# Kernel optimization log

Hardware: AMD Instinct MI355X
Metric: run time of the kernel (lower is better)

Reference implementation:

```python
import math
import jax
import jax.numpy as jnp
from jax import lax

D_MODEL = 1024
BATCH = 8
SEQ = 8192
DEPTH = 2

GRID_W = 64
CTX_LEN = 256
GDN_HEADS = 8
GDN_DK = 128
GDN_DV = 128
GDN_QK = GDN_HEADS * GDN_DK
GDN_V = GDN_HEADS * GDN_DV
GDN_QKV = 2 * GDN_QK + GDN_V
SSM_INNER = 2 * D_MODEL
SSM_HEAD_DIM = 64
SSM_HEADS = SSM_INNER // SSM_HEAD_DIM
SSM_GROUPS = 8
SSM_HPG = SSM_HEADS // SSM_GROUPS
SSM_STATE = 128
SSM_GN = SSM_GROUPS * SSM_STATE
SSM_XBC = SSM_INNER + 2 * SSM_GN
CONV_K = 5
CHUNK = 64
D_FF = 4 * D_MODEL
DEEPNORM_ALPHA = (2 * DEPTH) ** 0.25
DEEPNORM_BETA = (8 * DEPTH) ** -0.25
LN_EPS = 1e-5
NORM_EPS = 1e-6
IN_SPLITS = (GDN_QKV, GDN_V, 2 * GDN_HEADS, 2 * GDN_HEADS, SSM_INNER, SSM_XBC, 2 * SSM_HEADS, D_MODEL, D_MODEL)
IN_DIM = sum(IN_SPLITS)


def split_cols(t):
    pts, acc = [], 0
    for s in IN_SPLITS[:-1]:
        acc += s
        pts.append(acc)
    return jnp.split(t, pts, axis=-1)


def layer_norm(t, g, b):
    tf = t.astype(jnp.float32)
    mu = jnp.mean(tf, -1, keepdims=True)
    var = jnp.mean(jnp.square(tf - mu), -1, keepdims=True)
    return ((tf - mu) * lax.rsqrt(var + LN_EPS)).astype(t.dtype) * g + b


def l2norm(t):
    return t * lax.rsqrt(jnp.sum(t * t, -1, keepdims=True) + NORM_EPS)


def dwconv(t, w):
    pad = w.shape[0] // 2
    L = t.shape[-2]
    tp = jnp.pad(t, [(0, 0)] * (t.ndim - 2) + [(pad, pad), (0, 0)])
    out = tp[..., 0:L, :] * w[0]
    for j in range(1, w.shape[0]):
        out = out + tp[..., j:j + L, :] * w[j]
    return out


def chunk_front(t, axis):
    n = t.shape[axis] // CHUNK
    t = t.reshape(t.shape[:axis] + (n, CHUNK) + t.shape[axis + 1:])
    return jnp.moveaxis(t, axis, 0)


def unchunk(t, axis):
    t = jnp.moveaxis(t, 0, axis)
    return t.reshape(t.shape[:axis] + (-1,) + t.shape[axis + 2:])


def mlp(h, w1, b1, w2, b2):
    return jnp.square(jax.nn.relu(h @ w1 + b1)) @ w2 + b2


def gdn_prep(qkv, a_raw, b_raw, A_log, dt_bias):
    Bsz, L, _ = qkv.shape
    qkv = qkv.astype(jnp.float32)

    def heads(t, d):
        return t.reshape(Bsz, L, GDN_HEADS, d).transpose(0, 2, 1, 3)

    q = l2norm(heads(qkv[..., :GDN_QK], GDN_DK)) * GDN_DK ** -0.5
    k = l2norm(heads(qkv[..., GDN_QK:2 * GDN_QK], GDN_DK))
    v = heads(qkv[..., 2 * GDN_QK:], GDN_DV)
    a = a_raw.astype(jnp.float32).reshape(Bsz, L, 2, GDN_HEADS)
    bt = b_raw.astype(jnp.float32).reshape(Bsz, L, 2, GDN_HEADS)
    g = (-jnp.exp(A_log.astype(jnp.float32)) * jax.nn.softplus(a + dt_bias.astype(jnp.float32))).transpose(2, 0, 3, 1)
    beta = jax.nn.sigmoid(bt).transpose(2, 0, 3, 1)
    return q, k, v, g, beta


def gdn_chunk_scan(q, k, v, g, beta, S0, with_out):
    strict = jnp.tril(jnp.ones((CHUNK, CHUNK), bool), -1)
    incl = jnp.tril(jnp.ones((CHUNK, CHUNK), bool))
    eye = jnp.eye(CHUNK, dtype=jnp.float32)
    xs = (chunk_front(q, 2), chunk_front(k, 2), chunk_front(v, 2), chunk_front(g, 2), chunk_front(beta, 2))

    def step(S, inp):
        qc, kc, vc, gc, bc = inp
        gcum = jnp.cumsum(gc, axis=-1)
        glast = gcum[..., -1:]
        diff = gcum[..., :, None] - gcum[..., None, :]
        kk = jnp.einsum('bhid,bhjd->bhij', kc, kc)
        a_mat = jnp.where(strict, bc[..., :, None] * kk * jnp.exp(jnp.where(strict, diff, 0.0)), 0.0)
        rhs = jnp.concatenate([(bc * jnp.exp(gcum))[..., None] * kc, bc[..., None] * vc], axis=-1)
        wu = lax.linalg.triangular_solve(eye + a_mat, rhs, left_side=True, lower=True, unit_diagonal=True)
        w_blk, u_blk = wu[..., :GDN_DK], wu[..., GDN_DK:]
        v_new = u_blk - jnp.einsum('bhck,bhkv->bhcv', w_blk, S)
        S_next = jnp.exp(glast)[..., None] * S + jnp.einsum('bhck,bhcv->bhkv', kc * jnp.exp(glast - gcum)[..., None], v_new)
        if not with_out:
            return S_next, None
        qk = jnp.where(incl, jnp.einsum('bhid,bhjd->bhij', qc, kc) * jnp.exp(jnp.where(incl, diff, 0.0)), 0.0)
        o = jnp.einsum('bhck,bhkv->bhcv', qc * jnp.exp(gcum)[..., None], S) + jnp.einsum('bhij,bhjv->bhiv', qk, v_new)
        return S_next, o

    S_final, o = lax.scan(step, S0, xs)
    return S_final, (unchunk(o, 2) if with_out else None)


def gdn_bidir(lat, ctx, with_ctx_out):
    q, k, v, g, beta = lat
    qc, kc, vc, gc, bc = ctx
    S0 = jnp.zeros((q.shape[0], GDN_HEADS, GDN_DK, GDN_DV), jnp.float32)
    f = lambda t: jnp.flip(t, axis=2)
    s_f, oc_f = gdn_chunk_scan(qc, kc, vc, gc[0], bc[0], S0, with_ctx_out)
    s_b, oc_b = gdn_chunk_scan(f(qc), f(kc), f(vc), f(gc[1]), f(bc[1]), S0, with_ctx_out)
    _, o_f = gdn_chunk_scan(q, k, v, g[0], beta[0], s_f, True)
    _, o_b = gdn_chunk_scan(f(q), f(k), f(v), f(g[1]), f(beta[1]), s_b, True)
    o = o_f + f(o_b)
    o_c = (oc_f + f(oc_b)) if with_ctx_out else None
    return o, o_c


def gdn_gated_norm(o, gate, w):
    o = jnp.swapaxes(o, 1, 2)
    o = o * lax.rsqrt(jnp.mean(o * o, -1, keepdims=True) + NORM_EPS)
    Bsz, L = o.shape[:2]
    return (o.astype(gate.dtype) * w * jax.nn.silu(gate.reshape(Bsz, L, GDN_HEADS, GDN_DV))).reshape(Bsz, L, GDN_V)


def ssm_prep(xbc, dt_raw, A_log, dt_bias):
    Bsz, L, _ = xbc.shape
    xbc = xbc.astype(jnp.float32)
    xs = xbc[..., :SSM_INNER].reshape(Bsz, L, SSM_GROUPS, SSM_HPG, SSM_HEAD_DIM)
    Bm = xbc[..., SSM_INNER:SSM_INNER + SSM_GN].reshape(Bsz, L, SSM_GROUPS, SSM_STATE)
    Cm = xbc[..., SSM_INNER + SSM_GN:].reshape(Bsz, L, SSM_GROUPS, SSM_STATE)
    dt = jax.nn.softplus(dt_raw.astype(jnp.float32).reshape(Bsz, L, 2, SSM_HEADS) + dt_bias.astype(jnp.float32))
    dt = jnp.moveaxis(dt, 2, 0).reshape(2, Bsz, L, SSM_GROUPS, SSM_HPG)
    a_neg = -jnp.exp(A_log.astype(jnp.float32)).reshape(2, SSM_GROUPS, SSM_HPG)
    return xs, dt, a_neg, Bm, Cm


def ssd_chunk_scan(x, dt, a_neg, Bm, Cm, S0, with_out):
    incl = jnp.tril(jnp.ones((CHUNK, CHUNK), bool))
    xs = (chunk_front(x * dt[..., None], 1), chunk_front(dt * a_neg, 1), chunk_front(Bm, 1), chunk_front(Cm, 1))

    def step(S, inp):
        xdt, la, bc, cc = inp
        gcum = jnp.cumsum(la, axis=1)
        glast = gcum[:, -1]
        S_next = jnp.exp(glast)[..., None, None] * S + jnp.einsum('bcgn,bcgh,bcghp->bghnp', bc, jnp.exp(glast[:, None] - gcum), xdt)
        if not with_out:
            return S_next, None
        gt = jnp.moveaxis(gcum, 1, -1)
        diff = gt[..., :, None] - gt[..., None, :]
        decay = jnp.where(incl, jnp.exp(jnp.where(incl, diff, 0.0)), 0.0)
        cb = jnp.einsum('bign,bjgn->bgij', cc, bc)
        y = jnp.einsum('bgij,bghij,bjghp->bighp', cb, decay, xdt) + jnp.einsum('bign,bigh,bghnp->bighp', cc, jnp.exp(gcum), S)
        return S_next, y

    S_final, y = lax.scan(step, S0, xs)
    return S_final, (unchunk(y, 1) if with_out else None)


def ssd_bidir(lat, ctx, a_neg, D_skip, with_ctx_out):
    x, dt, Bm, Cm = lat
    xc, dtc, Bc, Cc = ctx
    S0 = jnp.zeros((x.shape[0], SSM_GROUPS, SSM_HPG, SSM_STATE, SSM_HEAD_DIM), jnp.float32)
    f = lambda t: jnp.flip(t, axis=1)
    d = D_skip.astype(jnp.float32).reshape(SSM_GROUPS, SSM_HPG, 1)
    s_f, yc_f = ssd_chunk_scan(xc, dtc[0], a_neg[0], Bc, Cc, S0, with_ctx_out)
    s_b, yc_b = ssd_chunk_scan(f(xc), f(dtc[1]), a_neg[1], f(Bc), f(Cc), S0, with_ctx_out)
    _, y_f = ssd_chunk_scan(x, dt[0], a_neg[0], Bm, Cm, s_f, True)
    _, y_b = ssd_chunk_scan(f(x), f(dt[1]), a_neg[1], f(Bm), f(Cm), s_b, True)
    y = y_f + f(y_b) + d * x
    y_c = (yc_f + f(yc_b) + d * xc) if with_ctx_out else None
    return y, y_c


def ssm_gated_norm(y, z, w):
    t = y * jax.nn.silu(z.astype(jnp.float32))
    shp = t.shape
    t = t.reshape(shp[:-1] + (SSM_GROUPS, -1))
    t = t * lax.rsqrt(jnp.mean(t * t, -1, keepdims=True) + NORM_EPS)
    return t.reshape(shp).astype(z.dtype) * w


def raster_to_cols_grid(t, rows):
    Bsz, L, C = t.shape
    return t.reshape(Bsz, rows, GRID_W, C).transpose(0, 2, 1, 3)


def cols_to_raster(t, rows):
    Bsz, L, C = t.shape
    return t.reshape(Bsz, GRID_W, rows, C).transpose(0, 2, 1, 3).reshape(Bsz, L, C)


def mixer(h, hc, rows, w_in, gdn_conv_w, gdn_A_log, gdn_dt_bias, gdn_norm_w,
          ssm_conv_w, ssm_conv_b, ssm_A_log, ssm_dt_bias, ssm_D, ssm_norm_w,
          w_proj_gdn, w_proj_ssm, w_out, with_ctx_out):
    Bsz, L, _ = h.shape
    qkv, gout, a_raw, b_raw, z, xbc, dt_raw, gate_a, gate_b = split_cols(h @ w_in)
    qkv_c, gout_c, a_c, b_c, z_c, xbc_c, dt_c, gate_ac, gate_bc = split_cols(hc @ w_in)

    qkv = jax.nn.silu(dwconv(qkv.reshape(Bsz, rows, GRID_W, GDN_QKV), gdn_conv_w).reshape(Bsz, L, GDN_QKV))
    qkv_c = jax.nn.silu(dwconv(qkv_c, gdn_conv_w))
    o, o_c = gdn_bidir(gdn_prep(qkv, a_raw, b_raw, gdn_A_log, gdn_dt_bias),
                       gdn_prep(qkv_c, a_c, b_c, gdn_A_log, gdn_dt_bias), with_ctx_out)
    y_a = gdn_gated_norm(o, gout, gdn_norm_w)

    xbc = jax.nn.silu(dwconv(raster_to_cols_grid(xbc, rows), ssm_conv_w) + ssm_conv_b).reshape(Bsz, L, SSM_XBC)
    dt_cols = raster_to_cols_grid(dt_raw, rows).reshape(Bsz, L, 2 * SSM_HEADS)
# ... rest of the reference not shown
```

## Files before the change

kernel.hip:

```cpp
#include <hip/hip_runtime.h>
#include <hip/hip_cooperative_groups.h>
#include <cstdio>
namespace cg = cooperative_groups;

typedef unsigned short bf16_t;
typedef short bf16x8 __attribute__((ext_vector_type(8)));
typedef float f32x4 __attribute__((ext_vector_type(4)));
typedef float f32x2 __attribute__((ext_vector_type(2)));
typedef unsigned u32x4 __attribute__((ext_vector_type(4)));

constexpr int D = 1024, SEQ = 8192, LC = 256;
constexpr int G = 2, NGRP = 4;
constexpr int MLAT = G * SEQ, MCTX = G * LC, MG = MLAT + MCTX;
constexpr int IN_DIM = 12384, LDP = 12416;
constexpr int C_GOUT = 3072, C_A = 4096, C_B = 4112, C_Z = 4128, C_XBC = 6176, C_DT = 10272, C_GA = 10336, C_GB = 11360;
constexpr float DN_ALPHA = 1.4142135623730951f;

constexpr size_t SZ_WIN = (size_t)LDP * 1024 * 2;
constexpr size_t OFF_WIN = 0;
constexpr size_t OFF_WPG = OFF_WIN + SZ_WIN;
constexpr size_t OFF_WPS = OFF_WPG + 2097152;
constexpr size_t OFF_WOUT = OFF_WPS + 4194304;
constexpr size_t OFF_WFF1 = OFF_WOUT + 2097152;
constexpr size_t OFF_WFF2 = OFF_WFF1 + 8388608;
constexpr size_t OFF_MODP = OFF_WFF2 + 8388608;
constexpr size_t OFF_MOD = OFF_MODP + (size_t)2 * 16 * 9 * 6144 * 4;
constexpr size_t OFF_XSC = OFF_MOD + (size_t)2 * 9 * 6144 * 4;
constexpr size_t OFF_H = OFF_XSC + (size_t)2048 * 1024 * 4;
constexpr size_t OFF_P = OFF_H + (size_t)MG * 1024 * 2;
constexpr size_t OFF_QKV = OFF_P + (size_t)MG * LDP * 2;
constexpr size_t OFF_XBC = OFF_QKV + (size_t)MG * 3072 * 2;
constexpr size_t OFF_GBF = OFF_XBC + (size_t)MG * 4096 * 2;
constexpr size_t OFF_DTF = OFF_GBF + (size_t)MG * 32 * 4;
constexpr size_t OFF_OF = OFF_DTF + (size_t)MG * 128 * 4;
constexpr size_t OFF_OB = OFF_OF + (size_t)MG * 1024 * 2;
constexpr size_t OFF_YF = OFF_OB + (size_t)MG * 1024 * 2;
constexpr size_t OFF_YB = OFF_YF + (size_t)MG * 2048 * 2;
constexpr size_t OFF_TMB = OFF_YB + (size_t)MG * 2048 * 2;
constexpr int GDN_NITEM = G * 8 * 2 * 264;
constexpr size_t OFF_BAR = OFF_TMB + (size_t)GDN_NITEM * 2048 * 2;
constexpr size_t WS_TOTAL = OFF_BAR + 16384;
static_assert(WS_TOTAL <= ((size_t)1024 << 20), "workspace plan exceeds 1 GiB");

struct Params {
  const float *x, *c, *ctx, *c_ctx, *w_mod, *b_mod, *w_in, *gdn_conv_w, *gdn_A_log, *gdn_dt_bias, *gdn_norm_w;
  const float *ssm_conv_w, *ssm_conv_b, *ssm_A_log, *ssm_dt_bias, *ssm_D, *ssm_norm_w, *w_proj_gdn, *w_proj_ssm, *w_out;
  const float *ln1_g, *ln1_b, *w_ff1, *b_ff1, *w_ff2, *b_ff2, *ln2_g, *ln2_b;
  float* out;
  unsigned char* ws;
};

constexpr int SMEM_BYTES = 73728;


__device__ __forceinline__ int TIDX() { int t = threadIdx.x; asm volatile("" : "+v"(t)); return t; }
__device__ __forceinline__ int BIDX() { int t = blockIdx.x; asm volatile("" : "+s"(t)); return t; }
__device__ __forceinline__ int GDIM() { int t = gridDim.x; asm volatile("" : "+s"(t)); return t; }
__device__ __forceinline__ float bf2f(bf16_t b) { return __uint_as_float(((unsigned)b) << 16); }
__device__ __forceinline__ bf16_t f2bf(float f) { unsigned u = __float_as_uint(f); u += 0x7fffu + ((u >> 16) & 1u); return (bf16_t)(u >> 16); }
typedef __bf16 bf16v2 __attribute__((ext_vector_type(2)));
__device__ __forceinline__ unsigned pack2(float a, float b) { const f32x2 v = (f32x2){a, b}; const bf16v2 h = __builtin_convertvector(v, bf16v2); return __builtin_bit_cast(unsigned, h); }
__device__ __forceinline__ float lo16(unsigned v) { return __uint_as_float(v << 16); }
__device__ __forceinline__ float hi16(unsigned v) { return __uint_as_float(v & 0xffff0000u); }
#define UNPACK8(v, f) { f[0] = lo16(v.x); f[1] = hi16(v.x); f[2] = lo16(v.y); f[3] = hi16(v.y); f[4] = lo16(v.z); f[5] = hi16(v.z); f[6] = lo16(v.w); f[7] = hi16(v.w); }
__device__ __forceinline__ uint4 pack8(const float* f) { uint4 r; r.x = pack2(f[0], f[1]); r.y = pack2(f[2], f[3]); r.z = pack2(f[4], f[5]); r.w = pack2(f[6], f[7]); return r; }
__device__ __forceinline__ float sigmoidf_(float x) { return __builtin_amdgcn_rcpf(1.f + __expf(-x)); }
__device__ __forceinline__ float siluf_(float x) { return x * __builtin_amdgcn_rcpf(1.f + __expf(-x)); }
__device__ __forceinline__ float softplusf_(float x) { return x > 20.f ? x : log1pf(__expf(x)); }
template <int CTRL> __device__ __forceinline__ float dppf(float x) { return __builtin_bit_cast(float, __builtin_amdgcn_mov_dpp(__builtin_bit_cast(int, x), CTRL, 0xf, 0xf, true)); }
__device__ __forceinline__ float reduce16(float x) { x += dppf<0xB1>(x); x += dppf<0x4E>(x); x += dppf<0x141>(x); x += dppf<0x140>(x); return x; }

__device__ __forceinline__ float* xs_row(const Params& p, int g, int r) {
  return (r < MLAT) ? p.out + ((size_t)g * MLAT + r) * D : (float*)(p.ws + OFF_XSC) + ((size_t)g * MCTX + (r - MLAT)) * D;
}
__device__ __forceinline__ const float* xin_row(const Params& p, int l, int g, int r) {
  if (l == 0) return (r < MLAT) ? p.x + ((size_t)g * MLAT + r) * D : p.ctx + ((size_t)g * MCTX + (r - MLAT)) * D;
  return xs_row(p, g, r);
}
__device__ __forceinline__ int mod_row(int g, int r) { return r < MLAT ? g * G + r / SEQ : 8; }
__device__ __forceinline__ int gdn_rowof(int b_l, int dir, int s) {
  if (s < 256) { const int i = dir ? 255 - s : s; return MLAT + b_l * 256 + i; }
  const int i = s - 256; return b_l * 8192 + (dir ? 8191 - i : i);
}
__device__ __forceinline__ int ssd_rowof(int b_l, int dir, int s) {
  if (s < 256) { const int i = dir ? 255 - s : s; return MLAT + b_l * 256 + i; }
  const int j = s - 256; const int pos = dir ? 8191 - j : j; return b_l * 8192 + (pos & 127) * 64 + (pos >> 7);
}

__device__ __forceinline__ void transpose_phase(const float* __restrict__ src, bf16_t* __restrict__ dst, int K, int N, int Npad, float* tile) {
  const int tid = TIDX(), tk = K / 64, tn = Npad / 64;
  const int c = tid & 63, r4 = tid >> 6;
  for (int t = BIDX(); t < tk * tn; t += GDIM()) {
    const int kt = t % tk, nt = t / tk, k0 = kt * 64, n0 = nt * 64;
    __syncthreads();
#pragma unroll 4
    for (int i = 0; i < 16; ++i) { const int r = i * 4 + r4, n = n0 + c; tile[r * 65 + c] = (n < N) ? src[(size_t)(k0 + r) * N + n] : 0.f; }
    __syncthreads();
#pragma unroll 4
    for (int i = 0; i < 16; ++i) { const int nn = i * 4 + r4; dst[(size_t)(n0 + nn) * K + k0 + c] = f2bf(tile[c * 65 + nn]); }
  }
}

__device__ __forceinline__ void modpart_phase(const Params& p, float* sm) {
  const int tid = TIDX();
  float* MODP = (float*)(p.ws + OFF_MODP);
  for (int item = BIDX(); item < 2 * 24 * 16; item += GDIM()) {
    const int l = item / 384, rem = item % 384, cbk = rem / 16, ks = rem % 16;
    __syncthreads();
    for (int i = tid; i < 9 * 64; i += 256) { const int r = i / 64, k = ks * 64 + (i % 64); const float v = (r < 8) ? p.c[r * D + k] : p.c_ctx[k]; sm[i] = siluf_(v); }
    __syncthreads();
    const int col = cbk * 256 + tid;
    float acc[9];
#pragma unroll
    for (int r = 0; r < 9; ++r) acc[r] = 0.f;
    const float* wp = p.w_mod + ((size_t)l * D + ks * 64) * 6144 + col;
#pragma unroll 8
    for (int k = 0; k < 64; ++k) { const float w = wp[(size_t)k * 6144];
#pragma unroll
      for (int r = 0; r < 9; ++r) acc[r] += sm[r * 64 + k] * w; }
#pragma unroll
    for (int r = 0; r < 9; ++r) MODP[(((size_t)l * 16 + ks) * 9 + r) * 6144 + col] = acc[r];
  }
}
__device__ __forceinline__ void modfinal_phase(const Params& p) {
  const float* MODP = (const float*)(p.ws + OFF_MODP);
  float* MOD = (float*)(p.ws + OFF_MOD);
  for (int i = BIDX() * 256 + TIDX(); i < 2 * 9 * 6144; i += GDIM() * 256) {
    const int l = i / (9 * 6144), rem = i % (9 * 6144), col = rem % 6144;
    float s = p.b_mod[l * 6144 + col];
    for (int ks = 0; ks < 16; ++ks) s += MODP[((size_t)l * 16 + ks) * 9 * 6144 + rem];
    MOD[i] = s;
  }
}

__device__ __forceinline__ void modulate_phase(const Params& p, int l, int g) {
  const float* MOD = (const float*)(p.ws + OFF_MOD) + (size_t)l * 9 * 6144;
  bf16_t* H = (bf16_t*)(p.ws + OFF_H);
  for (int i = BIDX() * 256 + TIDX(); i < MG * 128; i += GDIM() * 256) {
    const int r = i >> 7, ch = (i & 127) * 8;
    const float* xr = xin_row(p, l, g, r) + ch;
    const float* m = MOD + (size_t)mod_row(g, r) * 6144;
    const float4 x0 = *(const float4*)xr, x1 = *(const float4*)(xr + 4);
    const float4 sh0 = *(const float4*)(m + ch), sh1 = *(const float4*)(m + ch + 4);
    const float4 sc0 = *(const float4*)(m + 1024 + ch), sc1 = *(const float4*)(m + 1024 + ch + 4);
    float f[8] = {x0.x * (1.f + sc0.x) + sh0.x, x0.y * (1.f + sc0.y) + sh0.y, x0.z * (1.f + sc0.z) + sh0.z, x0.w * (1.f + sc0.w) + sh0.w,
                  x1.x * (1.f + sc1.x) + sh1.x, x1.y * (1.f + sc1.y) + sh1.y, x1.z * (1.f + sc1.z) + sh1.z, x1.w * (1.f + sc1.w) + sh1.w};
    *(uint4*)(H + (size_t)r * D + ch) = pack8(f);
  }
}

struct Seg { const bf16_t* ap; const bf16_t* bp; int lda, ldb, nk; };

__device__ __forceinline__ bool tile_coord_sub(int it, int nM, int nN, int nb, int v, int& mt, int& nt) {
  long s;
  if ((nb & 7) == 0) { const int per = nb >> 3; s = (long)it * nb + (v & 7) * per + (v >> 3); } else s = (long)it * nb + v;
  if (s >= (long)nM * nN) return false;
  const int band = (int)(s / (8 * nN)), r = (int)(s - (long)band * 8 * nN);
  const int bsz = (nM - band * 8) < 8 ? (nM - band * 8) : 8;
  nt = r / bsz; mt = band * 8 + (r % bsz);
  return true;
}
__device__ __forceinline__ bool tile_coord(int it, int nM, int nN, int& mt, int& nt) { return tile_coord_sub(it, nM, nN, GDIM(), BIDX(), mt, nt); }
__device__ __forceinline__ int inproj_ntile(int part, int e) {
  if (part == 0) return e < 24 ? e : (e == 24 ? 32 : 23 + e);
  return e < 8 ? 24 + e : (e < 23 ? 25 + e : 58 + e);
}

#define ZERO_ACC(acc) { _Pragma("unroll") for (int i_ = 0; i_ < 4; ++i_) { _Pragma("unroll") for (int j_ = 0; j_ < 4; ++j_) acc[i_][j_] = (f32x4){0.f, 0.f, 0.f, 0.f}; } }
#define EPI_LOOP(...) { const int lane_ = TIDX() & 63, w_ = TIDX() >> 6; \
  _Pragma("unroll") for (int i_ = 0; i_ < 4; ++i_) { const int row = m0 + (w_ >> 1) * 64 + i_ * 16 + (lane_ & 15); \
  _Pragma("unroll") for (int j_ = 0; j_ < 4; ++j_) { const int col = n0 + (w_ & 1) * 64 + j_ * 16 + (lane_ >> 4) * 4; f32x4& v = acc[i_][j_]; __VA_ARGS__ } } }

__device__ __forceinline__ int perm_brow(int lr) { return 8 * ((lr & 15) >> 2) + 4 * ((lr >> 4) & 1) + (lr & 3); }
#define EPI8_LOOP(...) { const int lane_ = TIDX() & 63, w_ = TIDX() >> 6; \
  _Pragma("unroll") for (int i_ = 0; i_ < 4; ++i_) { const int row = m0 + (w_ >> 1) * 64 + i_ * 16 + (lane_ & 15); \
  _Pragma("unroll") for (int a_ = 0; a_ < 2; ++a_) { const int col = n0 + (w_ & 1) * 64 + a_ * 32 + (lane_ >> 4) * 8; f32x4& v0 = acc[i_][2 * a_]; f32x4& v1 = acc[i_][2 * a_ + 1]; __VA_ARGS__ } } }

template <class Prob>
__device__ __forceinline__ void gemm_stream(Prob& pr, bf16_t* sm) {
  const int tid = TIDX(), lane = tid & 63, w = tid >> 6, wr = w >> 1, wc = w & 1;
  const int lr = tid >> 3, lk = (tid & 7) * 8;
  const int fr = lane & 15, fq = lane >> 4;
  const int aoff = (wr * 64 + fr) * 72 + fq * 8, boff = 9216 + (wc * 64 + fr) * 72 + fq * 8;
  const int soff = lr * 72 + lk;
  Seg cur, nxt;
  if (!pr.seg(0, cur, lr, lk)) return;
  bool has_nxt = pr.seg(1, nxt, lr, lk);
  u32x4 r0a[4], r0b[4], r1a[4], r1b[4];
#pragma unroll
  for (int i = 0; i < 4; ++i) { r0a[i] = (u32x4){0u, 0u, 0u, 0u}; r0b[i] = r0a[i]; r1a[i] = r0a[i]; r1b[i] = r0a[i]; }
  f32x4 acc[4][4];
#define GS_LOAD(RA, RB, KT) { const int kt_ = (KT); const bf16_t* ap_ = cur.ap; const bf16_t* bp_ = cur.bp; int lda_ = cur.lda, ldb_ = cur.ldb; \
    if (kt_ < cur.nk) { ap_ += kt_ * 64; bp_ += kt_ * 64; } \
    else if (has_nxt) { ap_ = nxt.ap + (kt_ - cur.nk) * 64; bp_ = nxt.bp + (kt_ - cur.nk) * 64; lda_ = nxt.lda; ldb_ = nxt.ldb; } \
      \
    _Pragma("unroll") for (int i = 0; i < 4; ++i) { RA[i] = *(const u32x4*)(ap_ + (size_t)i * 32 * lda_); RB[i] = *(const u32x4*)(bp_ + (size_t)i * 32 * ldb_); } }
#define GS_STORE(RA, RB, KT, STAGE) { bf16_t* st_ = (STAGE) + soff; \
    _Pragma("unroll") for (int i = 0; i < 4; ++i) { *(u32x4*)(st_ + i * 32 * 72) = RA[i]; *(u32x4*)(st_ + 9216 + i * 32 * 72) = RB[i]; } }
#define GS_COMPUTE(STAGE) { const bf16_t* cs_ = (STAGE); bf16x8 af0[4], bf0[4], af1[4], bf1[4]; \
    _Pragma("unroll") for (int i = 0; i < 4; ++i) { af0[i] = *(const bf16x8*)(cs_ + aoff + i * 16 * 72); bf0[i] = *(const bf16x8*)(cs_ + boff + i * 16 * 72); } \
    _Pragma("unroll") for (int i = 0; i < 4; ++i) { af1[i] = *(const bf16x8*)(cs_ + aoff + i * 16 * 72 + 32); bf1[i] = *(const bf16x8*)(cs_ + boff + i * 16 * 72 + 32); } \
    _Pragma("unroll") for (int i = 0; i < 4; ++i) { _Pragma("unroll") for (int j = 0; j < 4; ++j) acc[i][j] = __builtin_amdgcn_mfma_f32_16x16x32_bf16(bf0[j], af0[i], acc[i][j], 0, 0, 0); } \
    _Pragma("unroll") for (int i = 0; i < 4; ++i) { _Pragma("unroll") for (int j = 0; j < 4; ++j) acc[i][j] = __builtin_amdgcn_mfma_f32_16x16x32_bf16(bf1[j], af1[i], acc[i][j], 0, 0, 0); } }
#define GS_SCHED() { __builtin_amdgcn_sched_group_barrier(0x100, 8, 0); \
    _Pragma("unroll") for (int q_ = 0; q_ < 8; ++q_) { __builtin_amdgcn_sched_group_barrier(0x008, 2, 0); __builtin_amdgcn_sched_group_barrier(0x100, 1, 0); __builtin_amdgcn_sched_group_barrier(0x020, 1, 0); } \
    _Pragma("unroll") for (int q_ = 0; q_ < 8; ++q_) { __builtin_amdgcn_sched_group_barrier(0x008, 2, 0); __builtin_amdgcn_sched_group_barrier(0x200, 1, 0); } }
  GS_LOAD(r0a, r0b, 0)
  __syncthreads();
  GS_STORE(r0a, r0b, 0, sm)
  __syncthreads();
  GS_LOAD(r0a, r0b, 1)
  __builtin_amdgcn_sched_barrier(0);
  for (int idx = 0;; ++idx) {
    pr.begin(idx, acc);
    for (int kt = 0; kt < cur.nk; kt += 2) {
      GS_LOAD(r1a, r1b, kt + 2)
      GS_COMPUTE(sm)
      GS_STORE(r0a, r0b, kt + 1, sm + 18432)
      GS_SCHED()
      __syncthreads();
      GS_LOAD(r0a, r0b, kt + 3)
      GS_COMPUTE(sm + 18432)
      GS_STORE(r1a, r1b, kt + 2, sm)
      GS_SCHED()
      __syncthreads();
    }
    pr.end(idx, acc);
    if (!has_nxt) break;
    cur = nxt; has_nxt = pr.seg(idx + 2, nxt, lr, lk);
  }
#undef GS_LOAD
#undef GS_STORE
#undef GS_COMPUTE
#undef GS_SCHED
}

__device__ __forceinline__ void gemm_inproj_phase(const Params& p, bf16_t* sm, int part, int nb, int v) {
  struct Pr {
    const bf16_t* A; const bf16_t* W; bf16_t* P; int nM, nN, part, nb, v;
    __device__ bool seg(int idx, Seg& s, int lr, int lk) const { int mt, e; if (!tile_coord_sub(idx, nM, nN, nb, v, mt, e)) return false; const int nt = inproj_ntile(part, e);
      s.ap = A + (size_t)(mt * 128 + lr) * D + lk; s.bp = W + (size_t)(nt * 128 + perm_brow(lr)) * D + lk; s.lda = D; s.ldb = D; s.nk = 16; return true; }
    __device__ void begin(int, f32x4 (&acc)[4][4]) const { ZERO_ACC(acc) }
    __device__ void end(int idx, f32x4 (&acc)[4][4]) const { int mt, e; tile_coord_sub(idx, nM, nN, nb, v, mt, e); const int m0 = mt * 128, n0 = inproj_ntile(part, e) * 128;
      EPI8_LOOP({ uint4 o; o.x = pack2(v0[0], v0[1]); o.y = pack2(v0[2], v0[3]); o.z = pack2(v1[0], v1[1]); o.w = pack2(v1[2], v1[3]); *(uint4*)(P + (size_t)row * LDP + col) = o; }) }
  } pr{(const bf16_t*)(p.ws + OFF_H), (const bf16_t*)(p.ws + OFF_WIN), (bf16_t*)(p.ws + OFF_P), MG / 128, part == 0 ? 58 : 39, part, nb, v};
  gemm_stream(pr, sm);
}
__device__ __forceinline__ void gemm_proj_phase(const Params& p, int M, bf16_t* sm) {
  struct Pr {
    const bf16_t* YA; const bf16_t* YBn; const bf16_t* Wg; const bf16_t* Ws; const bf16_t* P; bf16_t* U; int nM, nN;
    __device__ bool seg(int idx, Seg& s, int lr, int lk) const { int mt, nt; if (!tile_coord(idx >> 1, nM, nN, mt, nt)) return false;
      if ((idx & 1) == 0) { s.ap = YA + (size_t)(mt * 128 + lr) * 1024 + lk; s.bp = Wg + (size_t)(nt * 128 + perm_brow(lr)) * 1024 + lk; s.lda = 1024; s.ldb = 1024; s.nk = 16; }
      else { s.ap = YBn + (size_t)(mt * 128 + lr) * 2048 + lk; s.bp = Ws + (size_t)(nt * 128 + perm_brow(lr)) * 2048 + lk; s.lda = 2048; s.ldb = 2048; s.nk = 32; }
      return true; }
    __device__ void begin(int idx, f32x4 (&acc)[4][4]) const { if ((idx & 1) == 0) ZERO_ACC(acc) }
    __device__ void end(int idx, f32x4 (&acc)[4][4]) const { int mt, nt; tile_coord(idx >> 1, nM, nN, mt, nt); const int m0 = mt * 128, n0 = nt * 128;
      if ((idx & 1) == 0) {
        EPI8_LOOP({ const uint4 ga = *(const uint4*)(P + (size_t)row * LDP + C_GA + col); const uint4 gb = *(const uint4*)(P + (size_t)row * LDP + C_GB + col);
          v0[0] *= (1.f + __expf(-lo16(gb.x))) / (1.f + __expf(-lo16(ga.x))); v0[1] *= (1.f + __expf(-hi16(gb.x))) / (1.f + __expf(-hi16(ga.x)));
          v0[2] *= (1.f + __expf(-lo16(gb.y))) / (1.f + __expf(-lo16(ga.y))); v0[3] *= (1.f + __expf(-hi16(gb.y))) / (1.f + __expf(-hi16(ga.y)));
          v1[0] *= (1.f + __expf(-lo16(gb.z))) / (1.f + __expf(-lo16(ga.z))); v1[1] *= (1.f + __expf(-hi16(gb.z))) / (1.f + __expf(-hi16(ga.z)));
          v1[2] *= (1.f + __expf(-lo16(gb.w))) / (1.f + __expf(-lo16(ga.w))); v1[3] *= (1.f + __expf(-hi16(gb.w))) / (1.f + __expf(-hi16(ga.w))); })
      } else {
        EPI8_LOOP({ const uint4 gb = *(const uint4*)(P + (size_t)row * LDP + C_GB + col);
          uint4 o; o.x = pack2(v0[0] * sigmoidf_(lo16(gb.x)), v0[1] * sigmoidf_(hi16(gb.x))); o.y = pack2(v0[2] * sigmoidf_(lo16(gb.y)), v0[3] * sigmoidf_(hi16(gb.y)));
          o.z = pack2(v1[0] * sigmoidf_(lo16(gb.z)), v1[1] * sigmoidf_(hi16(gb.z))); o.w = pack2(v1[2] * sigmoidf_(lo16(gb.w)), v1[3] * sigmoidf_(hi16(gb.w)));
          *(uint4*)(U + (size_t)row * D + col) = o; })
      } }
  } pr{(const bf16_t*)(p.ws + OFF_QKV), (const bf16_t*)(p.ws + OFF_QKV) + (size_t)MG * 1024, (const bf16_t*)(p.ws + OFF_WPG), (const bf16_t*)(p.ws + OFF_WPS),
       (const bf16_t*)(p.ws + OFF_P), (bf16_t*)(p.ws + OFF_H), M / 128, 8};
  gemm_stream(pr, sm);
}
__device__ __forceinline__ void gemm_wout_phase(const Params& p, int l, int g, int M, bf16_t* sm) {
  struct Pr {
    const Params& p; int l, g; const bf16_t* U; const bf16_t* W; const float* MOD; int nM, nN;
    __device__ bool seg(int idx, Seg& s, int lr, int lk) const { int mt, nt; if (!tile_coord(idx, nM, nN, mt, nt)) return false;
      s.ap = U + (size_t)(mt * 128 + lr) * D + lk; s.bp = W + (size_t)(nt * 128 + perm_brow(lr)) * D + lk; s.lda = D; s.ldb = D; s.nk = 16; return true; }
    __device__ void begin(int, f32x4 (&acc)[4][4]) const { ZERO_ACC(acc) }
    __device__ void end(int idx, f32x4 (&acc)[4][4]) const { int mt, nt; tile_coord(idx, nM, nN, mt, nt); const int m0 = mt * 128, n0 = nt * 128;
      EPI8_LOOP({ const float* xp = xin_row(p, l, g, row) + col; const float* gp = MOD + (size_t)mod_row(g, row) * 6144 + 2048 + col; float* op = xs_row(p, g, row) + col;
        const float4 xa = *(const float4*)xp, xb = *(const float4*)(xp + 4), ga = *(const float4*)gp, gb = *(const float4*)(gp + 4);
        float4 oa, ob; oa.x = DN_ALPHA * xa.x + ga.x * v0[0]; oa.y = DN_ALPHA * xa.y + ga.y * v0[1]; oa.z = DN_ALPHA * xa.z + ga.z * v0[2]; oa.w = DN_ALPHA * xa.w + ga.w * v0[3];
        ob.x = DN_ALPHA * xb.x + gb.x * v1[0]; ob.y = DN_ALPHA * xb.y + gb.y * v1[1]; ob.z = DN_ALPHA * xb.z + gb.z * v1[2]; ob.w = DN_ALPHA * xb.w + gb.w * v1[3];
        *(float4*)op = oa; *(float4*)(op + 4) = ob; }) }
  } pr{p, l, g, (const bf16_t*)(p.ws + OFF_H), (const bf16_t*)(p.ws + OFF_WOUT), (const float*)(p.ws + OFF_MOD) + (size_t)l * 9 * 6144, M / 128, 8};
  gemm_stream(pr, sm);
}
__device__ __forceinline__ void gemm_ff1_phase(const Params& p, int l, int M, bf16_t* sm) {
  struct Pr {
    const bf16_t* H; const bf16_t* W; bf16_t* HID; const float* b1; int nM, nN;
    __device__ bool seg(int idx, Seg& s, int lr, int lk) const { int mt, nt; if (!tile_coord(idx, nM, nN, mt, nt)) return false;
      s.ap = H + (size_t)(mt * 128 + lr) * D + lk; s.bp = W + (size_t)(nt * 128 + perm_brow(lr)) * D + lk; s.lda = D; s.ldb = D; s.nk = 16; return true; }
    __device__ void begin(int, f32x4 (&acc)[4][4]) const { ZERO_ACC(acc) }
    __device__ void end(int idx, f32x4 (&acc)[4][4]) const { int mt, nt; tile_coord(idx, nM, nN, mt, nt); const int m0 = mt * 128, n0 = nt * 128;
      EPI8_LOOP({ const float4 ba = *(const float4*)(b1 + col), bb = *(const float4*)(b1 + col + 4);
        const float t0 = fmaxf(v0[0] + ba.x, 0.f), t1 = fmaxf(v0[1] + ba.y, 0.f), t2 = fmaxf(v0[2] + ba.z, 0.f), t3 = fmaxf(v0[3] + ba.w, 0.f);
        const float t4 = fmaxf(v1[0] + bb.x, 0.f), t5 = fmaxf(v1[1] + bb.y, 0.f), t6 = fmaxf(v1[2] + bb.z, 0.f), t7 = fmaxf(v1[3] + bb.w, 0.f);
        uint4 o; o.x = pack2(t0 * t0, t1 * t1); o.y = pack2(t2 * t2, t3 * t3); o.z = pack2(t4 * t4, t5 * t5); o.w = pack2(t6 * t6, t7 * t7);
        *(uint4*)(HID + (size_t)row * 4096 + col) = o; }) }
  } pr{(const bf16_t*)(p.ws + OFF_H), (const bf16_t*)(p.ws + OFF_WFF1), (bf16_t*)(p.ws + OFF_P), p.b_ff1 + (size_t)l * 4096, M / 128, 32};
  gemm_stream(pr, sm);
}
__device__ __forceinline__ void gemm_ff2_phase(const Params& p, int l, int g, int M, bf16_t* sm) {
  struct Pr {
    const Params& p; int g; const bf16_t* HID; const bf16_t* W; const float* MOD; const float* b2; int nM, nN;
    __device__ bool seg(int idx, Seg& s, int lr, int lk) const { int mt, nt; if (!tile_coord(idx, nM, nN, mt, nt)) return false;
      s.ap = HID + (size_t)(mt * 128 + lr) * 4096 + lk; s.bp = W + (size_t)(nt * 128 + perm_brow(lr)) * 4096 + lk; s.lda = 4096; s.ldb = 4096; s.nk = 64; return true; }
    __device__ void begin(int, f32x4 (&acc)[4][4]) const { ZERO_ACC(acc) }
    __device__ void end(int idx, f32x4 (&acc)[4][4]) const { int mt, nt; tile_coord(idx, nM, nN, mt, nt); const int m0 = mt * 128, n0 = nt * 128;
      EPI8_LOOP({ float* xp = xs_row(p, g, row) + col; const float* gp = MOD + (size_t)mod_row(g, row) * 6144 + 5120 + col;
        const float4 xa = *(const float4*)xp, xb = *(const float4*)(xp + 4), ba = *(const float4*)(b2 + col), bb = *(const float4*)(b2 + col + 4), ga = *(const float4*)gp, gb = *(const float4*)(gp + 4);
        float4 oa, ob; oa.x = DN_ALPHA * xa.x + ga.x * (v0[0] + ba.x); oa.y = DN_ALPHA * xa.y + ga.y * (v0[1] + ba.y); oa.z = DN_ALPHA * xa.z + ga.z * (v0[2] + ba.z); oa.w = DN_ALPHA * xa.w + ga.w * (v0[3] + ba.w);
        ob.x = DN_ALPHA * xb.x + gb.x * (v1[0] + bb.x); ob.y = DN_ALPHA * xb.y + gb.y * (v1[1] + bb.y); ob.z = DN_ALPHA * xb.z + gb.z * (v1[2] + bb.z); ob.w = DN_ALPHA * xb.w + gb.w * (v1[3] + bb.w);
        *(float4*)xp = oa; *(float4*)(xp + 4) = ob; }) }
  } pr{p, g, (const bf16_t*)(p.ws + OFF_P), (const bf16_t*)(p.ws + OFF_WFF2), (const float*)(p.ws + OFF_MOD) + (size_t)l * 9 * 6144, p.b_ff2 + (size_t)l * 1024, M / 128, 8};
  gemm_stream(pr, sm);
}

__device__ __forceinline__ void ln_phase(const Params& p, int l, int g, int M, const float* gam, const float* bet, bool write_h2) {
  const int lane = TIDX() & 63;
  const float* MOD = (const float*)(p.ws + OFF_MOD) + (size_t)l * 9 * 6144;
  bf16_t* H = (bf16_t*)(p.ws + OFF_H);
  const int stride = GDIM() * 4;
  for (int r0 = BIDX() * 4 + (TIDX() >> 6); r0 < M; r0 += 2 * stride) {
    const int r1 = r0 + stride; const bool has1 = r1 < M;
    float* xr0 = xs_row(p, g, r0); float* xr1 = xs_row(p, g, has1 ? r1 : r0);
    float4 v0[4], v1[4];
#pragma unroll
    for (int i = 0; i < 4; ++i) { v0[i] = *(const float4*)(xr0 + (i * 64 + lane) * 4); v1[i] = *(const float4*)(xr1 + (i * 64 + lane) * 4); }
    float s0 = 0.f, s1 = 0.f;
#pragma unroll
    for (int i = 0; i < 4; ++i) { s0 += v0[i].x + v0[i].y + v0[i].z + v0[i].w; s1 += v1[i].x + v1[i].y + v1[i].z + v1[i].w; }
#pragma unroll
    for (int o = 32; o >= 1; o >>= 1) { s0 += __shfl_xor(s0, o); s1 += __shfl_xor(s1, o); }
    const float mu0 = s0 * (1.f / 1024.f), mu1 = s1 * (1.f / 1024.f);
    float q0 = 0.f, q1 = 0.f;
#pragma unroll
    for (int i = 0; i < 4; ++i) {
      v0[i].x -= mu0; v0[i].y -= mu0; v0[i].z -= mu0; v0[i].w -= mu0; q0 += v0[i].x * v0[i].x + v0[i].y * v0[i].y + v0[i].z * v0[i].z + v0[i].w * v0[i].w;
      v1[i].x -= mu1; v1[i].y -= mu1; v1[i].z -= mu1; v1[i].w -= mu1; q1 += v1[i].x * v1[i].x + v1[i].y * v1[i].y + v1[i].z * v1[i].z + v1[i].w * v1[i].w;
    }
#pragma unroll
    for (int o = 32; o >= 1; o >>= 1) { q0 += __shfl_xor(q0, o); q1 += __shfl_xor(q1, o); }
    const float rs0 = rsqrtf(q0 * (1.f / 1024.f) + 1e-5f), rs1 = rsqrtf(q1 * (1.f / 1024.f) + 1e-5f);
    const float* m0 = MOD + (size_t)mod_row(g, r0) * 6144;
    const float* m1 = MOD + (size_t)mod_row(g, has1 ? r1 : r0) * 6144;
#pragma unroll
    for (int i = 0; i < 4; ++i) {
      const int ch = (i * 64 + lane) * 4;
      const float4 gg = *(const float4*)(gam + ch), bb = *(const float4*)(bet + ch);
      float4 o0, o1;
      o0.x = v0[i].x * rs0 * gg.x + bb.x; o0.y = v0[i].y * rs0 * gg.y + bb.y; o0.z = v0[i].z * rs0 * gg.z + bb.z; o0.w = v0[i].w * rs0 * gg.w + bb.w;
      o1.x = v1[i].x * rs1 * gg.x + bb.x; o1.y = v1[i].y * rs1 * gg.y + bb.y; o1.z = v1[i].z * rs1 * gg.z + bb.z; o1.w = v1[i].w * rs1 * gg.w + bb.w;
      *(float4*)(xr0 + ch) = o0;
      if (has1) *(float4*)(xr1 + ch) = o1;
      if (write_h2) {
        const float4 sh0 = *(const float4*)(m0 + 3072 + ch), sc0 = *(const float4*)(m0 + 4096 + ch);
        uint2 h; h.x = pack2(o0.x * (1.f + sc0.x) + sh0.x, o0.y * (1.f + sc0.y) + sh0.y); h.y = pack2(o0.z * (1.f + sc0.z) + sh0.z, o0.w * (1.f + sc0.w) + sh0.w);
        *(uint2*)(H + (size_t)r0 * D + ch) = h;
        if (has1) {
          const float4 sh1 = *(const float4*)(m1 + 3072 + ch), sc1 = *(const float4*)(m1 + 4096 + ch);
          h.x = pack2(o1.x * (1.f + sc1.x) + sh1.x, o1.y * (1.f + sc1.y) + sh1.y); h.y = pack2(o1.z * (1.f + sc1.z) + sh1.z, o1.w * (1.f + sc1.w) + sh1.w);
          *(uint2*)(H + (size_t)r1 * D + ch) = h;
        }
      }
    }
  }
}

__device__ __forceinline__ void conv_phase(const Params& p, int l) {
  const bf16_t* P = (const bf16_t*)(p.ws + OFF_P);
  bf16_t* QKV = (bf16_t*)(p.ws + OFF_QKV); bf16_t* XBC = (bf16_t*)(p.ws + OFF_XBC);
  float* GBF = (float*)(p.ws + OFF_GBF); float* DTF = (float*)(p.ws + OFF_DTF);
  const int nb = GDIM(), bid = BIDX(), tid = TIDX();
  const int vb = ((nb & 7) == 0) ? (bid & 7) * (nb >> 3) + (bid >> 3) : bid;
  const int gtid = vb * 256 + tid, gsz = nb * 256;
  {
    const float* cw = p.gdn_conv_w + (size_t)l * 5 * 3072;
    const int c = tid & 127, hh = tid >> 7;
    for (int item = vb; item < (MG / 32) * 3; item += nb) {
      const int third = item % 3, pp = item / 3;
      const int ch0 = third * 1024 + c * 8;
      const int t0 = (pp * 2 + hh) * 16;
      int lo, hi;
      if (t0 < MLAT) { lo = t0 & ~63; hi = lo + 64; } else { lo = MLAT + ((t0 - MLAT) & ~255); hi = lo + 256; }
      u32x4 raw[20];
#pragma unroll
      for (int i = 0; i < 20; ++i) { const int row = t0 - 2 + i; raw[i] = (row >= lo && row < hi) ? *(const u32x4*)(P + (size_t)row * LDP + ch0) : (u32x4){0u, 0u, 0u, 0u}; }
      float wt[5][8];
#pragma unroll
      for (int j = 0; j < 5; ++j) { const float4 w0 = *(const float4*)(cw + j * 3072 + ch0), w1 = *(const float4*)(cw + j * 3072 + ch0 + 4);
        wt[j][0] = w0.x; wt[j][1] = w0.y; wt[j][2] = w0.z; wt[j][3] = w0.w; wt[j][4] = w1.x; wt[j][5] = w1.y; wt[j][6] = w1.z; wt[j][7] = w1.w; }
      const float qsc = (third == 0) ? 0.08838834764831845f : 1.f;
#pragma unroll
      for (int t = 0; t < 16; ++t) {
        float acc[8];
#pragma unroll
        for (int e = 0; e < 8; ++e) acc[e] = 0.f;
#pragma unroll
        for (int j = 0; j < 5; ++j) {
          const u32x4 rw = raw[t + j];
#pragma unroll
          for (int e = 0; e < 4; ++e) { acc[2 * e] += lo16(rw[e]) * wt[j][2 * e]; acc[2 * e + 1] += hi16(rw[e]) * wt[j][2 * e + 1]; }
        }
        float ss = 0.f;
// ... 515 lines not shown
__device__ __forceinline__ unsigned xb_add(unsigned* p, unsigned v) { return __hip_atomic_fetch_add(p, v, __ATOMIC_RELAXED, __HIP_MEMORY_SCOPE_AGENT); }
__device__ __forceinline__ unsigned xb_xcc_id() { return (unsigned)__builtin_amdgcn_s_getreg((3 << 11) | 20) & 0xFu; }
#define XB_SPIN(cond, bar) do { unsigned _sp = 0; while (cond) { __builtin_amdgcn_s_sleep(1); \
    if ((++_sp & 255u) == 0u) { if (xb_ld(&(bar)[XB_TMO])) break; if (_sp > XB_SPIN_CAP) { atomicAdd(&(bar)[XB_TMO], 1u); break; } } } } while (0)

struct XcdBarrier {
    unsigned* bar; unsigned x;
    volatile LAS unsigned* st;
};

__device__ __forceinline__ XcdBarrier xcd_barrier_post(unsigned* bar, volatile LAS unsigned* st) {
    XcdBarrier b; b.bar = bar; b.x = xb_xcc_id(); b.st = st;
    if (threadIdx.x == 0) (void)xb_add(&bar[XB_XCNT(b.x)], 1u);
    return b;
}
__device__ __forceinline__ void xcd_barrier_complete(unsigned* bar, unsigned x, unsigned& nloc, unsigned& nx) {
    const unsigned G = gridDim.x * gridDim.y * gridDim.z;
    unsigned sum, cnt, mine, sp = 0u;
    for (;;) {
        sum = 0u; cnt = 0u; mine = 0u;
#pragma unroll
        for (unsigned j = 0; j < 16; ++j) { const unsigned c = xb_ld(&bar[XB_XCNT(j)]); sum += c; cnt += (c > 0u) ? 1u : 0u; mine = (j == x) ? c : mine; }
        if (sum == G) break;
        __builtin_amdgcn_s_sleep(1);
        if ((++sp & 255u) == 0u) { if (xb_ld(&bar[XB_TMO])) break; if (sp > XB_SPIN_CAP) { atomicAdd(&bar[XB_TMO], 1u); break; } }
    }
    nloc = mine > 0u ? mine : 1u; nx = cnt > 0u ? cnt : 1u;
}

__device__ __forceinline__ void xcd_barrier(const XcdBarrier& b) {
    asm volatile("s_waitcnt vmcnt(0)" ::: "memory");
    __syncthreads();
    if (threadIdx.x == 0) {
        unsigned* bar = b.bar;
        __builtin_amdgcn_s_waitcnt(0);
        unsigned nloc = b.st[0], nx = b.st[1];
        if (nloc == 0u) { xcd_barrier_complete(bar, b.x, nloc, nx); b.st[0] = nloc; b.st[1] = nx; }
        const unsigned old = xb_add(&bar[XB_XSUB(b.x)], 1u);
        const unsigned gen = old / nloc;
        if (old + 1u == (gen + 1u) * nloc) {
            __builtin_amdgcn_fence(__ATOMIC_RELEASE, "agent");
            asm volatile("s_waitcnt vmcnt(0)" ::: "memory");
            const unsigned og = xb_add(&bar[XB_TOP], 1u);
            const unsigned tg = og / nx;
            if (og + 1u == (tg + 1u) * nx) xb_add(&bar[XB_TOPGEN], 1u);
            else XB_SPIN(xb_ld(&bar[XB_TOPGEN]) == tg, bar);
            __builtin_amdgcn_fence(__ATOMIC_ACQUIRE, "agent");
            xb_add(&bar[XB_XGEN(b.x)], 1u);
            asm volatile("s_waitcnt vmcnt(0)" ::: "memory");
        } else {
            XB_SPIN(xb_ld(&bar[XB_XGEN(b.x)]) == gen, bar);
            __builtin_amdgcn_fence(__ATOMIC_ACQUIRE, "agent");
            asm volatile("s_waitcnt vmcnt(0)" ::: "memory");
        }
    }
    __syncthreads();
}

#ifndef STOP_AFTER
#define STOP_AFTER 0
#endif
#define SYNC() { xcd_barrier(xb); if (++nsync == STOP_AFTER) return; }
#define PH(CALL) { CALL; }
__global__ void __launch_bounds__(256, 2) mega(Params p) {
  cg::grid_group grid = cg::this_grid();
  int nsync = 0;
  __shared__ __attribute__((aligned(16))) unsigned char smem[SMEM_BYTES];
  __shared__ uint4 xb_words;
  if (threadIdx.x == 0) xb_words = make_uint4(0u, 0u, 0u, 0u);
  __syncthreads();
  XcdBarrier xb = xcd_barrier_post((unsigned*)(p.ws + OFF_BAR), (volatile LAS unsigned*)&xb_words);
  float* smf = (float*)smem; bf16_t* smh = (bf16_t*)smem;
  for (int l = 0; l < 2; ++l) {
    PH(transpose_phase(p.w_in + (size_t)l * 1024 * IN_DIM, (bf16_t*)(p.ws + OFF_WIN), 1024, IN_DIM, LDP, smf))
    PH(transpose_phase(p.w_proj_gdn + (size_t)l * 1024 * 1024, (bf16_t*)(p.ws + OFF_WPG), 1024, 1024, 1024, smf))
    PH(transpose_phase(p.w_proj_ssm + (size_t)l * 2048 * 1024, (bf16_t*)(p.ws + OFF_WPS), 2048, 1024, 1024, smf))
    PH(transpose_phase(p.w_out + (size_t)l * 1024 * 1024, (bf16_t*)(p.ws + OFF_WOUT), 1024, 1024, 1024, smf))
    PH(transpose_phase(p.w_ff1 + (size_t)l * 1024 * 4096, (bf16_t*)(p.ws + OFF_WFF1), 1024, 4096, 4096, smf))
    PH(transpose_phase(p.w_ff2 + (size_t)l * 4096 * 1024, (bf16_t*)(p.ws + OFF_WFF2), 4096, 1024, 1024, smf))
    if (l == 0) { PH(modpart_phase(p, smf)) grid.sync(); PH(modfinal_phase(p)) }
    SYNC();
    const bool last = (l == 1);
    const int Mpost = last ? MLAT : MG;
    for (int g = 0; g < NGRP; ++g) {
      PH(modulate_phase(p, l, g)) SYNC();
      PH(gemm_inproj_phase(p, smh, 0, GDIM(), BIDX())) SYNC();
      PH(conv_phase(p, l)) SYNC();
      PH(gdn_prep_phase(p, smem)) SYNC();
      {
        const int nb_ = GDIM(), v_ = BIDX();
        if (nb_ >= 512) { if (v_ < 256) { PH(scan_phase(p, smem, 256, v_)) } else { PH(gemm_inproj_phase(p, smh, 1, nb_ - 256, v_ - 256)) } }
        else { PH(scan_phase(p, smem, nb_, v_)) PH(gemm_inproj_phase(p, smh, 1, nb_, v_)) }
      }
      SYNC();
      PH(gnorm_phase(p, l, Mpost)) SYNC();
      PH(gemm_proj_phase(p, Mpost, smh)) SYNC();
      PH(gemm_wout_phase(p, l, g, Mpost, smh)) SYNC();
      PH(ln_phase(p, l, g, Mpost, p.ln1_g + l * D, p.ln1_b + l * D, true)) SYNC();
      PH(gemm_ff1_phase(p, l, Mpost, smh)) SYNC();
      PH(gemm_ff2_phase(p, l, g, Mpost, smh)) SYNC();
      PH(ln_phase(p, l, g, Mpost, p.ln2_g + l * D, p.ln2_b + l * D, false)) SYNC();
    }
  }
}

extern "C" void kernel_launch(void* const* d_in, const int* in_sizes, int n_in, void* d_out, int out_size, void* d_ws, size_t ws_size,
                              hipStream_t stream) {
  static int grid_blocks = 0;
  if (!grid_blocks) {
    int dev = 0, cus = 0, per_cu = 0;
    (void)hipGetDevice(&dev);
    (void)hipDeviceGetAttribute(&cus, hipDeviceAttributeMultiprocessorCount, dev);
    (void)hipOccupancyMaxActiveBlocksPerMultiprocessor(&per_cu, mega, 256, 0);
    if (per_cu > 2) per_cu = 2;
    grid_blocks = cus * per_cu;
    if (ws_size < WS_TOTAL) fprintf(stderr, "workspace too small: %zu < %zu\n", ws_size, WS_TOTAL);
  }
  Params p{};
  const float** pp = (const float**)&p;
  for (int i = 0; i < 28; ++i) pp[i] = (const float*)d_in[i];
  p.out = (float*)d_out;
  p.ws = (unsigned char*)d_ws;
  (void)hipMemsetAsync((unsigned char*)d_ws + OFF_BAR, 0, 16384, stream);
  void* args[] = {&p};
  hipError_t e = hipLaunchCooperativeKernel((void*)mega, dim3(grid_blocks), dim3(256), args, 0, stream);
  if (e != hipSuccess) fprintf(stderr, "cooperative launch failed: %s (grid %d)\n", hipGetErrorString(e), grid_blocks);
}
```

Measured before the change: 17.05 ms.

## Double-buffer modulated input and prefetch next group's in-projection during scan

```diff
diff --git a/kernel.hip b/kernel.hip
--- a/kernel.hip
+++ b/kernel.hip
@@ -39,7 +39,8 @@
 constexpr size_t OFF_TMB = OFF_YB + (size_t)MG * 2048 * 2;
 constexpr int GDN_NITEM = G * 8 * 2 * 264;
 constexpr size_t OFF_BAR = OFF_TMB + (size_t)GDN_NITEM * 2048 * 2;
-constexpr size_t WS_TOTAL = OFF_BAR + 16384;
+constexpr size_t OFF_HB = OFF_BAR + 16384;
+constexpr size_t WS_TOTAL = OFF_HB + (size_t)MG * 1024 * 2;
 static_assert(WS_TOTAL <= ((size_t)1024 << 20), "workspace plan exceeds 1 GiB");
 
 struct Params {
@@ -133,9 +134,9 @@
   }
 }
 
-__device__ __forceinline__ void modulate_phase(const Params& p, int l, int g) {
+__device__ __forceinline__ void modulate_phase(const Params& p, int l, int g, size_t hoff) {
   const float* MOD = (const float*)(p.ws + OFF_MOD) + (size_t)l * 9 * 6144;
-  bf16_t* H = (bf16_t*)(p.ws + OFF_H);
+  bf16_t* H = (bf16_t*)(p.ws + hoff);
   for (int i = BIDX() * 256 + TIDX(); i < MG * 128; i += GDIM() * 256) {
     const int r = i >> 7, ch = (i & 127) * 8;
     const float* xr = xin_row(p, l, g, r) + ch;
@@ -235,18 +236,18 @@
 #undef GS_SCHED
 }
 
-__device__ __forceinline__ void gemm_inproj_phase(const Params& p, bf16_t* sm, int part, int nb, int v) {
+__device__ __forceinline__ void gemm_inproj_phase(const Params& p, bf16_t* sm, int part, int nb, int v, size_t hoff, int e0, int e1) {
   struct Pr {
-    const bf16_t* A; const bf16_t* W; bf16_t* P; int nM, nN, part, nb, v;
-    __device__ bool seg(int idx, Seg& s, int lr, int lk) const { int mt, e; if (!tile_coord_sub(idx, nM, nN, nb, v, mt, e)) return false; const int nt = inproj_ntile(part, e);
+    const bf16_t* A; const bf16_t* W; bf16_t* P; int nM, nN, part, nb, v, e0;
+    __device__ bool seg(int idx, Seg& s, int lr, int lk) const { int mt, e; if (!tile_coord_sub(idx, nM, nN, nb, v, mt, e)) return false; const int nt = inproj_ntile(part, e0 + e);
       s.ap = A + (size_t)(mt * 128 + lr) * D + lk; s.bp = W + (size_t)(nt * 128 + perm_brow(lr)) * D + lk; s.lda = D; s.ldb = D; s.nk = 16; return true; }
     __device__ void begin(int, f32x4 (&acc)[4][4]) const { ZERO_ACC(acc) }
-    __device__ void end(int idx, f32x4 (&acc)[4][4]) const { int mt, e; tile_coord_sub(idx, nM, nN, nb, v, mt, e); const int m0 = mt * 128, n0 = inproj_ntile(part, e) * 128;
+    __device__ void end(int idx, f32x4 (&acc)[4][4]) const { int mt, e; tile_coord_sub(idx, nM, nN, nb, v, mt, e); const int m0 = mt * 128, n0 = inproj_ntile(part, e0 + e) * 128;
       EPI8_LOOP({ uint4 o; o.x = pack2(v0[0], v0[1]); o.y = pack2(v0[2], v0[3]); o.z = pack2(v1[0], v1[1]); o.w = pack2(v1[2], v1[3]); *(uint4*)(P + (size_t)row * LDP + col) = o; }) }
-  } pr{(const bf16_t*)(p.ws + OFF_H), (const bf16_t*)(p.ws + OFF_WIN), (bf16_t*)(p.ws + OFF_P), MG / 128, part == 0 ? 58 : 39, part, nb, v};
+  } pr{(const bf16_t*)(p.ws + hoff), (const bf16_t*)(p.ws + OFF_WIN), (bf16_t*)(p.ws + OFF_P), MG / 128, e1 - e0, part, nb, v, e0};
   gemm_stream(pr, sm);
 }
-__device__ __forceinline__ void gemm_proj_phase(const Params& p, int M, bf16_t* sm) {
+__device__ __forceinline__ void gemm_proj_phase(const Params& p, int M, bf16_t* sm, size_t hoff) {
   struct Pr {
     const bf16_t* YA; const bf16_t* YBn; const bf16_t* Wg; const bf16_t* Ws; const bf16_t* P; bf16_t* U; int nM, nN;
     __device__ bool seg(int idx, Seg& s, int lr, int lk) const { int mt, nt; if (!tile_coord(idx >> 1, nM, nN, mt, nt)) return false;
@@ -268,10 +269,10 @@
           *(uint4*)(U + (size_t)row * D + col) = o; })
       } }
   } pr{(const bf16_t*)(p.ws + OFF_QKV), (const bf16_t*)(p.ws + OFF_QKV) + (size_t)MG * 1024, (const bf16_t*)(p.ws + OFF_WPG), (const bf16_t*)(p.ws + OFF_WPS),
-       (const bf16_t*)(p.ws + OFF_P), (bf16_t*)(p.ws + OFF_H), M / 128, 8};
+       (const bf16_t*)(p.ws + OFF_P), (bf16_t*)(p.ws + hoff), M / 128, 8};
   gemm_stream(pr, sm);
 }
-__device__ __forceinline__ void gemm_wout_phase(const Params& p, int l, int g, int M, bf16_t* sm) {
+__device__ __forceinline__ void gemm_wout_phase(const Params& p, int l, int g, int M, bf16_t* sm, size_t hoff) {
   struct Pr {
     const Params& p; int l, g; const bf16_t* U; const bf16_t* W; const float* MOD; int nM, nN;
     __device__ bool seg(int idx, Seg& s, int lr, int lk) const { int mt, nt; if (!tile_coord(idx, nM, nN, mt, nt)) return false;
@@ -283,10 +284,10 @@
         float4 oa, ob; oa.x = DN_ALPHA * xa.x + ga.x * v0[0]; oa.y = DN_ALPHA * xa.y + ga.y * v0[1]; oa.z = DN_ALPHA * xa.z + ga.z * v0[2]; oa.w = DN_ALPHA * xa.w + ga.w * v0[3];
         ob.x = DN_ALPHA * xb.x + gb.x * v1[0]; ob.y = DN_ALPHA * xb.y + gb.y * v1[1]; ob.z = DN_ALPHA * xb.z + gb.z * v1[2]; ob.w = DN_ALPHA * xb.w + gb.w * v1[3];
         *(float4*)op = oa; *(float4*)(op + 4) = ob; }) }
-  } pr{p, l, g, (const bf16_t*)(p.ws + OFF_H), (const bf16_t*)(p.ws + OFF_WOUT), (const float*)(p.ws + OFF_MOD) + (size_t)l * 9 * 6144, M / 128, 8};
+  } pr{p, l, g, (const bf16_t*)(p.ws + hoff), (const bf16_t*)(p.ws + OFF_WOUT), (const float*)(p.ws + OFF_MOD) + (size_t)l * 9 * 6144, M / 128, 8};
   gemm_stream(pr, sm);
 }
-__device__ __forceinline__ void gemm_ff1_phase(const Params& p, int l, int M, bf16_t* sm) {
+__device__ __forceinline__ void gemm_ff1_phase(const Params& p, int l, int M, bf16_t* sm, size_t hoff) {
   struct Pr {
     const bf16_t* H; const bf16_t* W; bf16_t* HID; const float* b1; int nM, nN;
     __device__ bool seg(int idx, Seg& s, int lr, int lk) const { int mt, nt; if (!tile_coord(idx, nM, nN, mt, nt)) return false;
@@ -298,7 +299,7 @@
         const float t4 = fmaxf(v1[0] + bb.x, 0.f), t5 = fmaxf(v1[1] + bb.y, 0.f), t6 = fmaxf(v1[2] + bb.z, 0.f), t7 = fmaxf(v1[3] + bb.w, 0.f);
         uint4 o; o.x = pack2(t0 * t0, t1 * t1); o.y = pack2(t2 * t2, t3 * t3); o.z = pack2(t4 * t4, t5 * t5); o.w = pack2(t6 * t6, t7 * t7);
         *(uint4*)(HID + (size_t)row * 4096 + col) = o; }) }
-  } pr{(const bf16_t*)(p.ws + OFF_H), (const bf16_t*)(p.ws + OFF_WFF1), (bf16_t*)(p.ws + OFF_P), p.b_ff1 + (size_t)l * 4096, M / 128, 32};
+  } pr{(const bf16_t*)(p.ws + hoff), (const bf16_t*)(p.ws + OFF_WFF1), (bf16_t*)(p.ws + OFF_XBC), p.b_ff1 + (size_t)l * 4096, M / 128, 32};
   gemm_stream(pr, sm);
 }
 __device__ __forceinline__ void gemm_ff2_phase(const Params& p, int l, int g, int M, bf16_t* sm) {
@@ -313,14 +314,14 @@
         float4 oa, ob; oa.x = DN_ALPHA * xa.x + ga.x * (v0[0] + ba.x); oa.y = DN_ALPHA * xa.y + ga.y * (v0[1] + ba.y); oa.z = DN_ALPHA * xa.z + ga.z * (v0[2] + ba.z); oa.w = DN_ALPHA * xa.w + ga.w * (v0[3] + ba.w);
         ob.x = DN_ALPHA * xb.x + gb.x * (v1[0] + bb.x); ob.y = DN_ALPHA * xb.y + gb.y * (v1[1] + bb.y); ob.z = DN_ALPHA * xb.z + gb.z * (v1[2] + bb.z); ob.w = DN_ALPHA * xb.w + gb.w * (v1[3] + bb.w);
         *(float4*)xp = oa; *(float4*)(xp + 4) = ob; }) }
-  } pr{p, g, (const bf16_t*)(p.ws + OFF_P), (const bf16_t*)(p.ws + OFF_WFF2), (const float*)(p.ws + OFF_MOD) + (size_t)l * 9 * 6144, p.b_ff2 + (size_t)l * 1024, M / 128, 8};
+  } pr{p, g, (const bf16_t*)(p.ws + OFF_XBC), (const bf16_t*)(p.ws + OFF_WFF2), (const float*)(p.ws + OFF_MOD) + (size_t)l * 9 * 6144, p.b_ff2 + (size_t)l * 1024, M / 128, 8};
   gemm_stream(pr, sm);
 }
 
-__device__ __forceinline__ void ln_phase(const Params& p, int l, int g, int M, const float* gam, const float* bet, bool write_h2) {
+__device__ __forceinline__ void ln_phase(const Params& p, int l, int g, int M, const float* gam, const float* bet, bool write_h2, size_t hoff) {
   const int lane = TIDX() & 63;
   const float* MOD = (const float*)(p.ws + OFF_MOD) + (size_t)l * 9 * 6144;
-  bf16_t* H = (bf16_t*)(p.ws + OFF_H);
+  bf16_t* H = (bf16_t*)(p.ws + hoff);
   const int stride = GDIM() * 4;
   for (int r0 = BIDX() * 4 + (TIDX() >> 6); r0 < M; r0 += 2 * stride) {
     const int r1 = r0 + stride; const bool has1 = r1 < M;
@@ -1002,24 +1003,35 @@
     SYNC();
     const bool last = (l == 1);
     const int Mpost = last ? MLAT : MG;
+    constexpr int PRE = 19;
+    PH(modulate_phase(p, l, 0, OFF_H)) SYNC();
+    PH(gemm_inproj_phase(p, smh, 0, GDIM(), BIDX(), OFF_H, 0, 58)) SYNC();
     for (int g = 0; g < NGRP; ++g) {
-      PH(modulate_phase(p, l, g)) SYNC();
-      PH(gemm_inproj_phase(p, smh, 0, GDIM(), BIDX())) SYNC();
-      PH(conv_phase(p, l)) SYNC();
+      const bool more = (g + 1 < NGRP);
+      const size_t hcur = (g & 1) ? OFF_HB : OFF_H, hnxt = (g & 1) ? OFF_H : OFF_HB;
+      PH(conv_phase(p, l))
+      if (more) { PH(modulate_phase(p, l, g + 1, hnxt)) }
+      SYNC();
       PH(gdn_prep_phase(p, smem)) SYNC();
       {
         const int nb_ = GDIM(), v_ = BIDX();
-        if (nb_ >= 512) { if (v_ < 256) { PH(scan_phase(p, smem, 256, v_)) } else { PH(gemm_inproj_phase(p, smh, 1, nb_ - 256, v_ - 256)) } }
-        else { PH(scan_phase(p, smem, nb_, v_)) PH(gemm_inproj_phase(p, smh, 1, nb_, v_)) }
+        if (nb_ >= 512) {
+          if (v_ < 256) { PH(scan_phase(p, smem, 256, v_)) }
+          else { PH(gemm_inproj_phase(p, smh, 1, nb_ - 256, v_ - 256, hcur, 0, 39)) if (more) { PH(gemm_inproj_phase(p, smh, 0, nb_ - 256, v_ - 256, hnxt, 0, PRE)) } }
+        } else {
+          PH(scan_phase(p, smem, nb_, v_)) PH(gemm_inproj_phase(p, smh, 1, nb_, v_, hcur, 0, 39))
+          if (more) { PH(gemm_inproj_phase(p, smh, 0, nb_, v_, hnxt, 0, PRE)) }
+        }
       }
       SYNC();
       PH(gnorm_phase(p, l, Mpost)) SYNC();
-      PH(gemm_proj_phase(p, Mpost, smh)) SYNC();
-      PH(gemm_wout_phase(p, l, g, Mpost, smh)) SYNC();
-      PH(ln_phase(p, l, g, Mpost, p.ln1_g + l * D, p.ln1_b + l * D, true)) SYNC();
-      PH(gemm_ff1_phase(p, l, Mpost, smh)) SYNC();
+      PH(gemm_proj_phase(p, Mpost, smh, hcur)) SYNC();
+      PH(gemm_wout_phase(p, l, g, Mpost, smh, hcur)) SYNC();
+      PH(ln_phase(p, l, g, Mpost, p.ln1_g + l * D, p.ln1_b + l * D, true, hcur)) SYNC();
+      PH(gemm_ff1_phase(p, l, Mpost, smh, hcur)) SYNC();
       PH(gemm_ff2_phase(p, l, g, Mpost, smh)) SYNC();
-      PH(ln_phase(p, l, g, Mpost, p.ln2_g + l * D, p.ln2_b + l * D, false)) SYNC();
+      PH(ln_phase(p, l, g, Mpost, p.ln2_g + l * D, p.ln2_b + l * D, false, hcur)) SYNC();
+      if (more) { PH(gemm_inproj_phase(p, smh, 0, GDIM(), BIDX(), hnxt, PRE, 58)) SYNC(); }
     }
   }
 }
```

After: 17.02 ms. About the same (-0.2%).
